# Kernel optimization log

Hardware: AMD Instinct MI355X
Metric: run time of the kernel (lower is better)

The kernel has to match this reference:

```python
"""One layer of a hybrid autoregressive decoder trunk with a Griffin-style gated parallel merge.

x: (BATCH, SEQ, D_MODEL) float32 residual stream -> returns (BATCH, SEQ, D_MODEL).

Per layer:
  n = RMSNorm(h)
  ONE combined input projection n @ w_in, columns partitioned into
    [short-conv B | C | h] [NSA q] [k_cmp v_cmp] [k_sel v_sel] [k_win v_win] [NSA branch gates] [merge gate conv | merge gate attn]
  mixer A: y_a = W_conv_out( B * causal_depthwise_conv3( C * h ) )
  mixer B: native sparse attention (NoPE), GQA 16 q heads / 4 kv heads, three branches
           (compressed blocks, gathered top-k selected blocks, sliding window), each with its own K/V,
           combined per head by sigmoid gates, then W_attn_out
  merged: h = h + W_o( sigmoid(g_a) * y_a + sigmoid(g_b) * y_b )
  h = h + SwiGLU(RMSNorm(h))
Final RMSNorm.
"""
import jax, jax.numpy as jnp
from jax import lax
import numpy as np

D_MODEL = 1024
BATCH = 4
SEQ = 4096
DEPTH = 1

CONV_DIM = 512
CONV_WIDTH = 3
N_HEADS = 16
N_KV_HEADS = 4
HEAD_DIM = 64
GROUP = N_HEADS // N_KV_HEADS
CMP_LEN = 32
CMP_STRIDE = 16
CMP_HIDDEN = 256
SEL_LEN = 64
SEL_TOP = 16
WINDOW = 512
Q_BLOCK = 64
N_NSA_BRANCHES = 3
D_FF = -(-8 * D_MODEL // (3 * 256)) * 256
EPS = 1e-6

Q_COLS = N_HEADS * HEAD_DIM
KV_COLS = N_KV_HEADS * HEAD_DIM
IN_SIZES = (CONV_DIM, CONV_DIM, CONV_DIM, Q_COLS,
            KV_COLS, KV_COLS, KV_COLS, KV_COLS, KV_COLS, KV_COLS,
            N_NSA_BRANCHES * N_HEADS, D_MODEL, D_MODEL)
IN_COLS = sum(IN_SIZES)


def _split_points():
    pts, acc = [], 0
    for s in IN_SIZES[:-1]:
        acc += s
        pts.append(acc)
    return pts


def rmsnorm(x, g):
    xf = x.astype(jnp.float32)
    y = xf * lax.rsqrt(jnp.mean(xf * xf, axis=-1, keepdims=True) + EPS)
    return (y * g.astype(jnp.float32)).astype(x.dtype)


def masked_softmax(s, mask):
    s = jnp.where(mask, s.astype(jnp.float32), -jnp.inf)
    m = jnp.max(s, axis=-1, keepdims=True)
    m = jnp.where(jnp.isfinite(m), m, 0.0)
    e = jnp.exp(s - m)
    return e / jnp.maximum(jnp.sum(e, axis=-1, keepdims=True), 1e-30)


def short_conv_mixer(b_gate, c_gate, h_in, conv_w, w_out):
    S = h_in.shape[1]
    u = c_gate * h_in
    up = jnp.pad(u, ((0, 0), (CONV_WIDTH - 1, 0), (0, 0)))
    conv = sum(up[:, k:k + S, :] * conv_w[k] for k in range(CONV_WIDTH))
    return (b_gate * conv) @ w_out


def compress(kv, pos, w1, w2, n_cmp):
    B = kv.shape[0]
    idx = jnp.arange(n_cmp)[:, None] * CMP_STRIDE + jnp.arange(CMP_LEN)[None, :]
    blk = kv[:, idx] + pos[None, None, :, None, :]
    blk = blk.transpose(0, 3, 1, 2, 4).reshape(B, N_KV_HEADS, n_cmp, CMP_LEN * HEAD_DIM)
    return jax.nn.gelu(blk @ w1) @ w2


def overlap_matrix(n_cmp, n_sel):
    cs = np.arange(n_cmp)[:, None] * CMP_STRIDE
    ss = np.arange(n_sel)[None, :] * SEL_LEN
    ov = np.maximum(0, np.minimum(cs + CMP_LEN, ss + SEL_LEN) - np.maximum(cs, ss))
    return jnp.asarray(ov / CMP_LEN, dtype=jnp.float32)


def nsa_attention(q, k_cmp, v_cmp, k_sel, v_sel, k_win, v_win, overlap, n_top):
    B, _, _, S, _ = q.shape
    n_cmp = k_cmp.shape[2]
    n_sel = k_sel.shape[2]
    scale = HEAD_DIM ** -0.5
    cmp_end = jnp.arange(n_cmp) * CMP_STRIDE + CMP_LEN - 1
    blk_ids = jnp.arange(n_sel)
    bi = jnp.arange(B)[:, None, None]
    hi = jnp.arange(N_KV_HEADS)[None, :, None]

    def block(b):
        q0 = b * Q_BLOCK
        qb = lax.dynamic_slice_in_dim(q, q0, Q_BLOCK, axis=3)
        t = q0 + jnp.arange(Q_BLOCK)
        s = jnp.einsum('bhgqd,bhnd->bhgqn', qb, k_cmp) * scale
        p_cmp = masked_softmax(s, cmp_end[None, :] <= t[:, None])
        o_cmp = jnp.einsum('bhgqn,bhnd->bhgqd', p_cmp.astype(v_cmp.dtype), v_cmp)
        imp = jnp.einsum('bhgqn,nm->bhqm', p_cmp, overlap)
        cur = t // SEL_LEN
        forced = (blk_ids[None, :] == 0) | (blk_ids[None, :] == cur[:, None]) | (blk_ids[None, :] == cur[:, None] - 1)
        imp = jnp.where(forced, jnp.inf, imp)
        imp = jnp.where(blk_ids[None, :] * SEL_LEN <= t[:, None], imp, -jnp.inf)
        top_val, top_idx = lax.top_k(imp, n_top)
        blk_ok = top_val > -jnp.inf
        flat = top_idx.reshape(B, N_KV_HEADS, Q_BLOCK * n_top)
        ks = k_sel[bi, hi, flat].reshape(B, N_KV_HEADS, Q_BLOCK, n_top * SEL_LEN, HEAD_DIM)
        vs = v_sel[bi, hi, flat].reshape(B, N_KV_HEADS, Q_BLOCK, n_top * SEL_LEN, HEAD_DIM)
        kpos = top_idx[..., None] * SEL_LEN + jnp.arange(SEL_LEN)
        smask = (kpos <= t[None, None, :, None, None]) & blk_ok[..., None]
        smask = smask.reshape(B, N_KV_HEADS, Q_BLOCK, n_top * SEL_LEN)
        s = jnp.einsum('bhgqd,bhqkd->bhgqk', qb, ks) * scale
        p = masked_softmax(s, smask[:, :, None])
        o_sel = jnp.einsum('bhgqk,bhqkd->bhgqd', p.astype(vs.dtype), vs)
        kw = lax.dynamic_slice_in_dim(k_win, q0, Q_BLOCK + WINDOW, axis=2)
        vw = lax.dynamic_slice_in_dim(v_win, q0, Q_BLOCK + WINDOW, axis=2)
        wpos = q0 - WINDOW + jnp.arange(Q_BLOCK + WINDOW)
        diff = t[:, None] - wpos[None, :]
        wmask = (diff >= 0) & (diff < WINDOW) & (wpos[None, :] >= 0)
        s = jnp.einsum('bhgqd,bhkd->bhgqk', qb, kw) * scale
        p = masked_softmax(s, wmask)
        o_win = jnp.einsum('bhgqk,bhkd->bhgqd', p.astype(vw.dtype), vw)
        return jnp.stack([o_cmp, o_sel, o_win], axis=0)

    out = lax.map(block, jnp.arange(S // Q_BLOCK))
    out = out.transpose(1, 2, 0, 5, 3, 4, 6)
    return out.reshape(N_NSA_BRANCHES, B, S, N_HEADS, HEAD_DIM)


def setup_inputs(seed: int = 0) -> dict:
    key = jax.random.key(seed)
    ks = jax.random.split(key, 20)
    L = DEPTH
    nrm = lambda k, shape, fan_in: jax.random.normal(k, shape, jnp.float32) * (fan_in ** -0.5)
    gain = lambda k, shape: 1.0 + 0.05 * jax.random.normal(k, shape, jnp.float32)
    return {
        "x": jax.random.normal(ks[0], (BATCH, SEQ, D_MODEL), jnp.float32),
        "w_in": nrm(ks[1], (L, D_MODEL, IN_COLS), D_MODEL),
        "conv_w": nrm(ks[2], (L, CONV_WIDTH, CONV_DIM), CONV_WIDTH),
        "w_conv_out": nrm(ks[3], (L, CONV_DIM, D_MODEL), CONV_DIM),
        "cmp_pos_k": 0.1 * jax.random.normal(ks[4], (L, CMP_LEN, HEAD_DIM), jnp.float32),
        "cmp_w1_k": nrm(ks[5], (L, CMP_LEN * HEAD_DIM, CMP_HIDDEN), CMP_LEN * HEAD_DIM),
        "cmp_w2_k": nrm(ks[6], (L, CMP_HIDDEN, HEAD_DIM), CMP_HIDDEN),
        "cmp_pos_v": 0.1 * jax.random.normal(ks[7], (L, CMP_LEN, HEAD_DIM), jnp.float32),
        "cmp_w1_v": nrm(ks[8], (L, CMP_LEN * HEAD_DIM, CMP_HIDDEN), CMP_LEN * HEAD_DIM),
        "cmp_w2_v": nrm(ks[9], (L, CMP_HIDDEN, HEAD_DIM), CMP_HIDDEN),
        "w_attn_out": nrm(ks[10], (L, Q_COLS, D_MODEL), Q_COLS),
        "w_o": nrm(ks[11], (L, D_MODEL, D_MODEL), D_MODEL),
        "g_mix": gain(ks[12], (L, D_MODEL)),
        "g_ffn": gain(ks[13], (L, D_MODEL)),
        "w_gate": nrm(ks[14], (L, D_MODEL, D_FF), D_MODEL),
        "w_up": nrm(ks[15], (L, D_MODEL, D_FF), D_MODEL),
        "w_down": nrm(ks[16], (L, D_FF, D_MODEL), D_FF),
        "g_final": gain(ks[17], (D_MODEL,)),
    }


def reference(x, w_in, conv_w, w_conv_out, cmp_pos_k, cmp_w1_k, cmp_w2_k, cmp_pos_v, cmp_w1_v, cmp_w2_v,
              w_attn_out, w_o, g_mix, g_ffn, w_gate, w_up, w_down, g_final):
    B, S, _ = x.shape
    n_cmp = (S - CMP_LEN) // CMP_STRIDE + 1
    n_sel = S // SEL_LEN
    n_top = min(SEL_TOP, n_sel)
    overlap = overlap_matrix(n_cmp, n_sel)
    split_pts = _split_points()
    h = x
    for l in range(DEPTH):
        n = rmsnorm(h, g_mix[l])
        proj = n @ w_in[l]
        (b_gate, c_gate, h_conv, q, k_c, v_c, k_s, v_s, k_w, v_w,
         g_br, g_conv, g_attn) = jnp.split(proj, split_pts, axis=-1)
        y_conv = short_conv_mixer(b_gate, c_gate, h_conv, conv_w[l], w_conv_out[l])
        q = q.reshape(B, S, N_KV_HEADS, GROUP, HEAD_DIM).transpose(0, 2, 3, 1, 4)
        kvh = lambda t: t.reshape(B, S, N_KV_HEADS, HEAD_DIM)
        k_cmp = compress(kvh(k_c), cmp_pos_k[l], cmp_w1_k[l], cmp_w2_k[l], n_cmp)
        v_cmp = compress(kvh(v_c), cmp_pos_v[l], cmp_w1_v[l], cmp_w2_v[l], n_cmp)
        selb = lambda t: kvh(t).reshape(B, n_sel, SEL_LEN, N_KV_HEADS, HEAD_DIM).transpose(0, 3, 1, 2, 4)
        winp = lambda t: jnp.pad(kvh(t).transpose(0, 2, 1, 3), ((0, 0), (0, 0), (WINDOW, 0), (0, 0)))
        o_all = nsa_attention(q, k_cmp, v_cmp, selb(k_s), selb(v_s), winp(k_w), winp(v_w), overlap, n_top)
        br_gates = jax.nn.sigmoid(g_br).reshape(B, S, N_NSA_BRANCHES, N_HEADS)
        o = jnp.einsum('bsch,cbshd->bshd', br_gates, o_all).reshape(B, S, Q_COLS)
        y_attn = o @ w_attn_out[l]
        mix = jax.nn.sigmoid(g_conv) * y_conv + jax.nn.sigmoid(g_attn) * y_attn
        h = h + mix @ w_o[l]
        n = rmsnorm(h, g_ffn[l])
        h = h + (jax.nn.silu(n @ w_gate[l]) * (n @ w_up[l])) @ w_down[l]
    return rmsnorm(h, g_final)
```

## Files before the change

### kernel.hip

```cpp
#include <hip/hip_runtime.h>
#include <hip/hip_cooperative_groups.h>
#include <cstdio>
#include <cstdint>
namespace cg = cooperative_groups;

#define LAS __attribute__((address_space(3)))
typedef unsigned short bf16_t;
typedef short bf16x8 __attribute__((ext_vector_type(8)));
typedef short s16x4 __attribute__((ext_vector_type(4)));
typedef float f32x4 __attribute__((ext_vector_type(4)));
typedef float f32x16 __attribute__((ext_vector_type(16)));
typedef unsigned u32x4 __attribute__((ext_vector_type(4)));
typedef unsigned u32x2 __attribute__((ext_vector_type(2)));
typedef float f32x2_t __attribute__((ext_vector_type(2)));
typedef __bf16 bf16x2_t __attribute__((ext_vector_type(2)));

constexpr int MTOK = 16384, DM = 1024, SEQ = 4096, NB = 4;
constexpr int PP = 6400;
constexpr int INCOLS = 6192;
constexpr int C_B = 0, C_C = 512, C_H = 1024, C_Q = 1536, C_KC = 2560, C_VC = 2816, C_KS = 3072, C_VS = 3328, C_KW = 3584, C_VW = 3840,
              C_GBR = 4096, C_GCONV = 4144, C_GATTN = 5168;
constexpr int DFF = 2816;
constexpr float EPS = 1e-6f;
constexpr float LOG2E = 1.4426950408889634f;
// ... 263 lines not shown
                if (++sp > (1u << 20)) { if (lane == 0) __hip_atomic_store(tmo, 1u, __ATOMIC_RELAXED, __HIP_MEMORY_SCOPE_AGENT); break; }
            }
            __builtin_amdgcn_fence(__ATOMIC_ACQUIRE, "agent");
            if (lane == 0) flag[0] = 1u;
        }
        asm volatile("s_waitcnt vmcnt(0) lgkmcnt(0)" ::: "memory"); __builtin_amdgcn_s_barrier(); asm volatile("" ::: "memory");
        if (lane < 32) { const unsigned* sl = xbuf + (size_t)(u.pm * BM + rl) * 4; float tot = 0.f;
#pragma unroll
            for (int t = 0; t < 4; ++t) tot += __uint_as_float(__hip_atomic_load(sl + t, __ATOMIC_RELAXED, __HIP_MEMORY_SCOPE_AGENT));
            S[rl] = __builtin_amdgcn_rsqf(tot * (1.0f / DM) + EPS); }
        asm volatile("s_waitcnt lgkmcnt(0)" ::: "memory"); __builtin_amdgcn_s_barrier(); asm volatile("" ::: "memory");
#pragma unroll
        for (int bj = 0; bj < 2; ++bj) { const int col = u.pn * BM + bj * HALF + wc * 32 + 8 * fq;
            const f32x4 g0 = *(const f32x4*)(gfin + col), g1 = *(const f32x4*)(gfin + col + 4);
#pragma unroll
            for (int ai = 0; ai < 2; ++ai)
#pragma unroll
                for (int m = 0; m < 4; ++m) { const int rl2 = ai * HALF + wr * 64 + m * 16 + fr; const float rs = S[rl2]; const size_t off = (size_t)(u.pm * BM + rl2) * DM + col;
                    *(f32x4*)(out + off) = acc[ai][bj][m][0] * rs * g0; *(f32x4*)(out + off + 4) = acc[ai][bj][m][1] * rs * g1; } }
    } };
}

namespace att {
constexpr int KB0 = 0, VB0 = 16384, IMP = 32768, IMPW = 65, SELM = IMP + 4 * 64 * IMPW * 4, WMASK = SELM + 512, WSF = WMASK + 64, STEPS = WSF + 8 * 32 * 4, QFR = STEPS + 8 * 128, ATT_LDS = QFR + 8 * 4096;
static_assert(ATT_LDS <= 143360, "attention LDS");
#define MFMA32(a, b, c) __builtin_amdgcn_mfma_f32_32x32x16_bf16((a), (b), (c), 0, 0, 0)
__device__ __forceinline__ int crow(int r, int hi) { return (r & 3) + 8 * (r >> 2) + 4 * hi; }
typedef short v4i16_t __attribute__((ext_vector_type(4)));
__device__ __forceinline__ s16x4 vtr(LAS const unsigned char* p) { return __builtin_bit_cast(s16x4, __builtin_amdgcn_ds_read_tr16_b64_v4i16((LAS v4i16_t*)p)); }

struct St { float m, l; f32x16 o0, o1; };

__device__ __forceinline__ void qk_tile(f32x16& p0, f32x16& p1, LAS const unsigned char* kb, LAS const unsigned char* qf, int r, int h) {
    bf16x8 k0[4], k1[4], qv[4];
#pragma unroll
    for (int d0 = 0; d0 < 4; ++d0) { k0[d0] = *(const LAS bf16x8*)(kb + (2 * d0 + h) * 1024 + r * 16); k1[d0] = *(const LAS bf16x8*)(kb + (2 * d0 + h) * 1024 + 512 + r * 16);
        qv[d0] = *(const LAS bf16x8*)(qf + d0 * 1024); }
#pragma unroll
    for (int i = 0; i < 16; ++i) { p0[i] = 0.f; p1[i] = 0.f; }
    __builtin_amdgcn_sched_barrier(0);
#pragma unroll
    for (int d0 = 0; d0 < 4; ++d0) { p0 = MFMA32(k0[d0], qv[d0], p0); p1 = MFMA32(k1[d0], qv[d0], p1); }
}
__device__ __forceinline__ void apply_mask(f32x16& p0, f32x16& p1, unsigned long long allow, int h) {
    if (__all(allow == ~0ull)) return;
    const unsigned long long a = allow >> (4 * h); const unsigned lo = (unsigned)a, hi = (unsigned)(a >> 32);
#pragma unroll
    for (int i = 0; i < 16; ++i) { const int cb = (i & 3) + 8 * (i >> 2);
        p0[i] = ((lo >> cb) & 1u) ? p0[i] : -INFINITY; p1[i] = ((hi >> cb) & 1u) ? p1[i] : -INFINITY; }
}
__device__ __forceinline__ float rowmax32(const f32x16& p0, const f32x16& p1) {
    float a = fmaxf(p0[0], p1[0]);
#pragma unroll
    for (int i = 1; i < 16; ++i) a = fmaxf(a, fmaxf(p0[i], p1[i]));
    return fmaxf(a, __shfl_xor(a, 32));
}
__device__ __forceinline__ void pv_tile(f32x16& o0, f32x16& o1, LAS const unsigned char* vb, const f32x16& p0, const f32x16& p1, int lane, int h) {
    bf16x8 pa[4];
#pragma unroll
    for (int s = 0; s < 4; ++s) { u32x4 w;
#pragma unroll
        for (int j = 0; j < 4; ++j) { const int i0 = 8 * (s & 1) + 2 * j; w[j] = (s < 2) ? pk2(p0[i0], p0[i0 + 1]) : pk2(p1[i0], p1[i0 + 1]); }
        pa[s] = __builtin_bit_cast(bf16x8, w); }
    LAS const unsigned char* vp = vb + ((lane >> 4) & 1) * 32 + (lane & 3) * 8 + (4 * h + ((lane & 15) >> 2)) * 64;
    s16x4 l0[4], h0[4], l1[4], h1[4];
#pragma unroll
    for (int s = 0; s < 4; ++s) { l0[s] = vtr(vp + s * 1024); h0[s] = vtr(vp + s * 1024 + 512); l1[s] = vtr(vp + 4096 + s * 1024); h1[s] = vtr(vp + 4096 + s * 1024 + 512); }
    __builtin_amdgcn_sched_barrier(0);
#pragma unroll
    for (int s = 0; s < 4; ++s) {
        const bf16x8 v0 = (bf16x8){l0[s][0], l0[s][1], l0[s][2], l0[s][3], h0[s][0], h0[s][1], h0[s][2], h0[s][3]};
        const bf16x8 v1 = (bf16x8){l1[s][0], l1[s][1], l1[s][2], l1[s][3], h1[s][0], h1[s][1], h1[s][2], h1[s][3]};
        o0 = MFMA32(pa[s], v0, o0); o1 = MFMA32(pa[s], v1, o1);
    }
}
__device__ __forceinline__ void tile_online(St& st, LAS const unsigned char* kb, LAS const unsigned char* vb, LAS const unsigned char* qr, unsigned long long allow,
                                            LAS float* wsf, int lane, int r, int h) {
    f32x16 p0, p1; qk_tile(p0, p1, kb, qr, r, h); __builtin_amdgcn_sched_barrier(0); apply_mask(p0, p1, allow, h);
    const float rm = rowmax32(p0, p1), mnew = fmaxf(st.m, rm), f = ex2(st.m - mnew); st.m = mnew;
    float ls = 0.f;
#pragma unroll
    for (int i = 0; i < 16; ++i) { p0[i] = ex2(p0[i] - mnew); p1[i] = ex2(p1[i] - mnew); ls += p0[i] + p1[i]; }
    st.l = st.l * f + ls;
    if (__any(f != 1.0f)) {
        if (h == 0) wsf[r] = f;
#pragma unroll
        for (int i = 0; i < 16; ++i) { const float fi = wsf[crow(i, h)]; st.o0[i] *= fi; st.o1[i] *= fi; }
    }
    pv_tile(st.o0, st.o1, vb, p0, p1, lane, h);
}
__device__ __forceinline__ void tile_stats(float& m, float& l, LAS const unsigned char* kb, LAS const unsigned char* qr, unsigned long long allow, int r, int h) {
    f32x16 p0, p1; qk_tile(p0, p1, kb, qr, r, h); __builtin_amdgcn_sched_barrier(0); apply_mask(p0, p1, allow, h);
    const float rm = rowmax32(p0, p1), mnew = fmaxf(m, rm), f = ex2(m - mnew); m = mnew;
    float ls = 0.f;
#pragma unroll
    for (int i = 0; i < 16; ++i) ls += ex2(p0[i] - mnew) + ex2(p1[i] - mnew);
    l = l * f + ls;
}
__device__ __forceinline__ void tile_exact(f32x16& o0, f32x16& o1, float m, float invl, LAS const unsigned char* kb, LAS const unsigned char* vb, LAS const unsigned char* qr,
                                           unsigned long long allow, LAS float* impw  , float& carry, int j, int lane, int r, int h) {
    f32x16 p0, p1; qk_tile(p0, p1, kb, qr, r, h); __builtin_amdgcn_sched_barrier(0); apply_mask(p0, p1, allow, h);
#pragma unroll
    for (int i = 0; i < 16; ++i) { p0[i] = ex2(p0[i] - m) * invl; p1[i] = ex2(p1[i] - m) * invl; }
#pragma unroll
    for (int pos = 0; pos < 8; ++pos) {
        const int half = pos >> 2, r4 = pos & 3;
        const float P0 = half ? p1[4 * r4] : p0[4 * r4], P1 = half ? p1[4 * r4 + 1] : p0[4 * r4 + 1], P2 = half ? p1[4 * r4 + 2] : p0[4 * r4 + 2], P3 = half ? p1[4 * r4 + 3] : p0[4 * r4 + 3];
        const float a = (P0 + P1) + (P2 + 0.5f * P3), b = 0.5f * P3;
        const float bx = __shfl_xor(b, 32);
        const float add = h ? bx : carry;
        impw[16 * j + 2 * pos + h] = a + add;
        carry = bx;
    }
    pv_tile(o0, o1, vb, p0, p1, lane, h);
}

__device__ __forceinline__ void qk_tile_c(f32x16& p0, f32x16& p1, LAS const unsigned char* kb, LAS const unsigned char* qf, const f32x16& c, int r, int h) {
    bf16x8 k0[4], k1[4], qv[4];
#pragma unroll
    for (int d0 = 0; d0 < 4; ++d0) { k0[d0] = *(const LAS bf16x8*)(kb + (2 * d0 + h) * 1024 + r * 16); k1[d0] = *(const LAS bf16x8*)(kb + (2 * d0 + h) * 1024 + 512 + r * 16);
        qv[d0] = *(const LAS bf16x8*)(qf + d0 * 1024); }
    __builtin_amdgcn_sched_barrier(0);
    p0 = MFMA32(k0[0], qv[0], c); p1 = MFMA32(k1[0], qv[0], c);
#pragma unroll
    for (int d0 = 1; d0 < 4; ++d0) { p0 = MFMA32(k0[d0], qv[d0], p0); p1 = MFMA32(k1[d0], qv[d0], p1); }
}
__device__ __forceinline__ unsigned long long lowmask(int n);
__device__ __forceinline__ void soft_pv(St& st, f32x16& x0, f32x16& x1, float cx, LAS const unsigned char* vb, bool first, int kind, int tq,
                                        LAS float* wsf, int lane, int r, int h) {
    if (first) st.m = cx;
    else { const float d = st.m - cx;
        if (__any(d != 0.f)) {
#pragma unroll
            for (int i = 0; i < 16; ++i) { x0[i] -= d; x1[i] -= d; } } }
    if (kind) apply_mask(x0, x1, kind == 1 ? lowmask(tq + 1) : ~lowmask(tq + 1), h);
    const float rm = rowmax32(x0, x1);
    if (first) {
        const float dl = (rm > -INFINITY) ? rm : 0.f; st.m += dl;
#pragma unroll
        for (int i = 0; i < 16; ++i) { x0[i] -= dl; x1[i] -= dl; }
    } else if (__any(rm > 8.0f)) {
        const float dl = fmaxf(rm, 0.f), f = ex2(-dl); st.m += dl; st.l *= f;
        if (h == 0) wsf[r] = f;
#pragma unroll
        for (int i = 0; i < 16; ++i) { x0[i] -= dl; x1[i] -= dl; }
#pragma unroll
        for (int i = 0; i < 16; ++i) { const float fi = wsf[crow(i, h)]; st.o0[i] *= fi; st.o1[i] *= fi; }
    }
    float ls = 0.f;
#pragma unroll
    for (int i = 0; i < 16; ++i) { x0[i] = ex2(x0[i]); x1[i] = ex2(x1[i]); ls += x0[i] + x1[i]; }
    st.l += ls;
    pv_tile(st.o0, st.o1, vb, x0, x1, lane, h);
}
__device__ __forceinline__ unsigned long long lowmask(int n) { return n >= 64 ? ~0ull : ((1ull << n) - 1ull); }

__device__ __forceinline__ void attn_unit(LAS unsigned char* lds, bf16_t* proj, const bf16_t* kcmp, const bf16_t* vcmp, int bh, int qb, int skipw) {
    int tid_ = threadIdx.x; asm volatile("" : "+v"(tid_));
    const int tid = tid_, lane = tid & 63, r = lane & 31, h = lane >> 5, wid = __builtin_amdgcn_readfirstlane(tid >> 6);
    const int b = bh >> 2, hk = bh & 3, g = wid >> 1, tq = (wid & 1) * 32 + r;
    const size_t row = (size_t)b * SEQ + (size_t)qb * 64 + tq;
    const int t = qb * 64 + tq;
    bf16_t* qp = proj + row * PP + C_Q + (hk * 4 + g) * 64;
    LAS unsigned char* qr = lds + QFR + wid * 4096 + lane * 16;
#pragma unroll
    for (int d0 = 0; d0 < 4; ++d0) *(LAS bf16x8*)(qr + d0 * 1024) = *(const bf16x8*)(qp + d0 * 16 + h * 8);
    float gate[3];
#pragma unroll
    for (int c = 0; c < 3; ++c) gate[c] = sigmoidf_(bf2f(proj[row * PP + C_GBR + c * 16 + hk * 4 + g]));
#ifdef GATE2X
    if (GATE2X & 1) gate[0] *= 2.f; if (GATE2X & 2) gate[1] *= 2.f; if (GATE2X & 4) gate[2] *= 2.f;
#endif
#ifdef GATEZ
    if (GATEZ & 1) gate[0] = 0.f; if (GATEZ & 2) gate[1] = 0.f; if (GATEZ & 4) gate[2] = 0.f;
#endif
    LAS float* wsf = (LAS float*)(lds + WSF) + wid * 32;
    LAS float* impw = (LAS float*)(lds + IMP) + (g * 64 + tq) * IMPW;
    const size_t krow = lane, kcol = wid * 8;
    const size_t vrow = 16 * (wid & 3) + (lane >> 2), vcol = 32 * (wid >> 2) + 8 * (lane & 3);
    LAS unsigned char* kst = lds + KB0 + wid * 1024 + lane * 16;
    LAS unsigned char* vst = lds + VB0 + wid * 1024 + lane * 16;
    u32x4 kreg, vreg;
    LAS float* osl = (LAS float*)(lds + IMP + wid * (32 * IMPW * 4)) + lane;
#define LDK(base, pitch) kreg = *(const u32x4*)((base) + krow * (size_t)(pitch) + kcol)
#define LDV(base, pitch) vreg = *(const u32x4*)((base) + vrow * (size_t)(pitch) + vcol)
#define STK(buf) *(LAS u32x4*)(kst + (buf) * 8192) = kreg
#define STV(buf) *(LAS u32x4*)(vst + (buf) * 8192) = vreg
#define KBUF(buf) (lds + KB0 + (buf) * 8192)
#define VBUF(buf) (lds + VB0 + (buf) * 8192)
// ... 40 lines not shown
            if (lane == 0 || lane == qb || lane == qb - 1) v = INFINITY;
            key[i] = (lane <= qb) ? __float_as_uint(fmaxf(v, 0.f)) : 0u; T[i] = 0u; }
#pragma unroll 1
        for (int bb = 30; bb >= 0; --bb) {
#pragma unroll
            for (int i = 0; i < 8; ++i) { const unsigned cand = T[i] | (1u << bb);
                const int c = __popcll(__ballot(key[i] >= cand) & valid); T[i] = (c >= 16) ? cand : T[i]; }
        }
#pragma unroll
        for (int i = 0; i < 8; ++i) { const int q = wid * 8 + i;
            const unsigned long long gt = __ballot(key[i] > T[i]) & valid, eq = __ballot(key[i] == T[i]) & valid;
            const int need = 16 - __popcll(gt);
            const bool pick = ((eq >> lane) & 1ull) && (__popcll(eq & lowmask(lane)) < need);
            const unsigned long long msk = gt | __ballot(pick);
            if (lane == 0) *(LAS unsigned long long*)(lds + SELM + q * 8) = msk;
            wor |= msk; }
        if (lane == 0) *(LAS unsigned long long*)(lds + WMASK + wid * 8) = wor;
    }
    __syncthreads();
    unsigned long long un = 0ull;
#pragma unroll
    for (int w = 0; w < 8; ++w) un |= *(LAS const unsigned long long*)(lds + WMASK + w * 8);
    { const unsigned ulo = __builtin_amdgcn_readfirstlane((unsigned)un), uhi = __builtin_amdgcn_readfirstlane((unsigned)(un >> 32)); un = ((unsigned long long)uhi << 32) | ulo; }
    const unsigned long long mysel = *(LAS const unsigned long long*)(lds + SELM + tq * 8);
    ACCUM_OUT(gate[0], true);
#ifdef PROBE_NOLD
    const bool NOLD = skipw != 0;
#else
    const bool NOLD = false;
#endif
    LAS unsigned char* steps = lds + STEPS + wid * 128;
    const int nsel = __popcll(un), j0w = qb >= 8 ? qb - 8 : 0, nwin = qb - j0w + 1, NS = nsel + nwin;
    if ((un >> lane) & 1ull) steps[__popcll(un & lowmask(lane))] = (unsigned char)lane;
    if (lane < nwin) steps[nsel + lane] = (unsigned char)(0x80 | (j0w + lane));
    {
        const bf16_t* ksb = proj + (size_t)b * SEQ * PP + C_KS + hk * 64;
#define STEP_CODE(s_) ((int)__builtin_amdgcn_readfirstlane((int)steps[(s_)]))
#define KSRC(code) (ksb + (size_t)((code) >> 7) * (C_KW - C_KS) + (size_t)((code) & 127) * 64 * PP)
#define VSRC(code) (ksb + (C_VS - C_KS) + (size_t)((code) >> 7) * (C_VW - C_VS) + (size_t)((code) & 127) * 64 * PP)
        st.m = 0.f; st.l = 0.f;
#pragma unroll
        for (int i = 0; i < 16; ++i) { st.o0[i] = 0.f; st.o1[i] = 0.f; }
        f32x16 pa0, pa1, pb0, pb1; float ca = 0.f, cb = 0.f;
        int code0 = STEP_CODE(0), code1 = NS > 1 ? STEP_CODE(1) : 0;
        LDK(KSRC(code0), PP); LDV(VSRC(code0), PP); STK(0); STV(0);
        if (NS > 1) LDK(KSRC(code1), PP);
        __syncthreads();
        {
          f32x16 cc;
#pragma unroll
          for (int i = 0; i < 16; ++i) cc[i] = 0.f;
          qk_tile_c(pa0, pa1, KBUF(0), qr, cc, r, h); ca = 0.f; }
        if (NS > 1) STK(1);
        __syncthreads();
#define SW_STEP(X0, X1, CX, Y0, Y1, CY, s_) do { \
            const int s = (s_); const int code = STEP_CODE(s); const bool hasn = s + 1 < NS, hasn2 = s + 2 < NS; \
            const int coden = hasn ? STEP_CODE(s + 1) : 0, coden2 = hasn2 ? STEP_CODE(s + 2) : 0; \
            if (hasn2 && !NOLD) LDK(KSRC(coden2), PP); \
            if (hasn && !NOLD) LDV(VSRC(coden), PP); \
            if (hasn) { CY = st.m; \
                const bool en = (coden & 0x80) ? true : (((mysel >> (coden & 127)) & 1ull) != 0ull); const float cv = en ? -st.m : -INFINITY; f32x16 cc; \
                _Pragma("unroll") for (int i = 0; i < 16; ++i) cc[i] = cv; \
                qk_tile_c(Y0, Y1, KBUF((s + 1) & 1), qr, cc, r, h); __builtin_amdgcn_sched_barrier(0); } \
            { const int jj = code & 127; const bool isw = (code & 0x80) != 0; const bool first = (s == 0) || (s == nsel); \
              if (s == nsel) {   \
                  const float lt = st.l + __shfl_xor(st.l, 32); ACCUM_OUT(gate[1] * __builtin_amdgcn_rcpf(fmaxf(lt, 1e-30f)), false); \
                  st.l = 0.f; _Pragma("unroll") for (int i = 0; i < 16; ++i) { st.o0[i] = 0.f; st.o1[i] = 0.f; } } \
              int kind = 0; if (jj == qb) kind = 1; else if (isw && jj == qb - 8) kind = 2; \
              soft_pv(st, X0, X1, CX, VBUF(s & 1), first, kind, tq, wsf, lane, r, h); } \
            if (hasn2 && !NOLD) STK(s & 1); \
            if (hasn && !NOLD) STV((s + 1) & 1); \
            __syncthreads(); } while (0)
#pragma unroll 1
        for (int s2 = 0; s2 < NS; s2 += 2) {
            SW_STEP(pa0, pa1, ca, pb0, pb1, cb, s2);
            if (s2 + 1 < NS) SW_STEP(pb0, pb1, cb, pa0, pa1, ca, s2 + 1);
        }
        const float lt = st.l + __shfl_xor(st.l, 32);
        if (h == 0) wsf[r] = gate[2] * __builtin_amdgcn_rcpf(fmaxf(lt, 1e-30f));
#undef SW_STEP
#undef STEP_CODE
#undef KSRC
#undef VSRC
    }
    {
        bf16_t* ob = proj + ((size_t)b * SEQ + (size_t)qb * 64 + (wid & 1) * 32) * PP + C_Q + (hk * 4 + g) * 64;
        if (!skipw)
#pragma unroll
        for (int i = 0; i < 16; ++i) { const int q = crow(i, h); const float sc = wsf[q];
            const float f0 = osl[(i * 2) * 64] + st.o0[i] * sc, f1 = osl[(i * 2 + 1) * 64] + st.o1[i] * sc;
            ob[(size_t)q * PP + r] = (bf16_t)(pk2(f0, 0.f) & 0xffffu); ob[(size_t)q * PP + 32 + r] = (bf16_t)(pk2(f1, 0.f) & 0xffffu); }
    }
#undef LDK
#undef LDV
#undef STK
#undef STV
#undef KBUF
#undef VBUF
#undef ACCUM_OUT
}
}

__device__ __forceinline__ float wave_sum(float v) {
#pragma unroll
    for (int o = 1; o < 64; o <<= 1) v += __shfl_xor(v, o);
    return v;
}
__device__ __forceinline__ void transpose_item(const float* W, int K, int N, bf16_t* WT, int ldt, int k0, int n0, int drow0, const float* kscale, float cscale, LAS float* scr, int lane) {
#pragma unroll 8
    for (int i = 0; i < 32; ++i) { const int kk = 2 * i + (lane >> 5); const int n = n0 + (lane & 31);
        float v = (n < N) ? W[(size_t)(k0 + kk) * N + n] : 0.f;
        if (kscale) v *= kscale[k0 + kk];
        scr[kk * 33 + (lane & 31)] = v * cscale; }
    asm volatile("s_waitcnt lgkmcnt(0)" ::: "memory");
// ... 269 lines not shown
```

Before: 1.206 ms.

## Rewrite selected/window attention loop as triple-buffered DMA pipeline with interleaved MFMA

Replaces the selected-block and sliding-window attention loop with a run_branch routine. It streams K/V tiles straight into LDS through global_load_lds across three rotating slots, and interleaves the QK^T MFMAs of the next tile with the softmax and PV MFMAs of the current one. Q fragments move from LDS into registers, and the rescale is lazy: it fires only when the row max exceeds a threshold. The two branches now run separately with padded step counts, which adds some dummy tiles and raises register pressure.

Result: faster. 1.177 ms (-2.4%).

```diff
diff --git a/kernel.hip b/kernel.hip
--- a/kernel.hip
+++ b/kernel.hip
@@ -309,7 +309,7 @@
 }
 
 namespace att {
-constexpr int KB0 = 0, VB0 = 16384, IMP = 32768, IMPW = 65, SELM = IMP + 4 * 64 * IMPW * 4, WMASK = SELM + 512, WSF = WMASK + 64, STEPS = WSF + 8 * 32 * 4, QFR = STEPS + 8 * 128, ATT_LDS = QFR + 8 * 4096;
+constexpr int KB0 = 0, VB0 = 24576, IMP = 49152, IMPW = 65, SELM = IMP + 4 * 64 * IMPW * 4, WMASK = SELM + 512, WSF = WMASK + 64, STEPS = WSF + 8 * 32 * 4, ATT_LDS = STEPS + 8 * 128;
 static_assert(ATT_LDS <= 143360, "attention LDS");
 #define MFMA32(a, b, c) __builtin_amdgcn_mfma_f32_32x32x16_bf16((a), (b), (c), 0, 0, 0)
 __device__ __forceinline__ int crow(int r, int hi) { return (r & 3) + 8 * (r >> 2) + 4 * hi; }
@@ -318,11 +318,11 @@
 
 struct St { float m, l; f32x16 o0, o1; };
 
-__device__ __forceinline__ void qk_tile(f32x16& p0, f32x16& p1, LAS const unsigned char* kb, LAS const unsigned char* qf, int r, int h) {
+__device__ __forceinline__ void qk_tile(f32x16& p0, f32x16& p1, LAS const unsigned char* kb, const bf16x8* qf, int r, int h) {
     bf16x8 k0[4], k1[4], qv[4];
 #pragma unroll
     for (int d0 = 0; d0 < 4; ++d0) { k0[d0] = *(const LAS bf16x8*)(kb + (2 * d0 + h) * 1024 + r * 16); k1[d0] = *(const LAS bf16x8*)(kb + (2 * d0 + h) * 1024 + 512 + r * 16);
-        qv[d0] = *(const LAS bf16x8*)(qf + d0 * 1024); }
+        qv[d0] = qf[d0]; }
 #pragma unroll
     for (int i = 0; i < 16; ++i) { p0[i] = 0.f; p1[i] = 0.f; }
     __builtin_amdgcn_sched_barrier(0);
@@ -361,7 +361,7 @@
         o0 = MFMA32(pa[s], v0, o0); o1 = MFMA32(pa[s], v1, o1);
     }
 }
-__device__ __forceinline__ void tile_online(St& st, LAS const unsigned char* kb, LAS const unsigned char* vb, LAS const unsigned char* qr, unsigned long long allow,
+__device__ __forceinline__ void tile_online(St& st, LAS const unsigned char* kb, LAS const unsigned char* vb, const bf16x8* qr, unsigned long long allow,
                                             LAS float* wsf, int lane, int r, int h) {
     f32x16 p0, p1; qk_tile(p0, p1, kb, qr, r, h); __builtin_amdgcn_sched_barrier(0); apply_mask(p0, p1, allow, h);
     const float rm = rowmax32(p0, p1), mnew = fmaxf(st.m, rm), f = ex2(st.m - mnew); st.m = mnew;
@@ -376,7 +376,7 @@
     }
     pv_tile(st.o0, st.o1, vb, p0, p1, lane, h);
 }
-__device__ __forceinline__ void tile_stats(float& m, float& l, LAS const unsigned char* kb, LAS const unsigned char* qr, unsigned long long allow, int r, int h) {
+__device__ __forceinline__ void tile_stats(float& m, float& l, LAS const unsigned char* kb, const bf16x8* qr, unsigned long long allow, int r, int h) {
     f32x16 p0, p1; qk_tile(p0, p1, kb, qr, r, h); __builtin_amdgcn_sched_barrier(0); apply_mask(p0, p1, allow, h);
     const float rm = rowmax32(p0, p1), mnew = fmaxf(m, rm), f = ex2(m - mnew); m = mnew;
     float ls = 0.f;
@@ -384,7 +384,7 @@
     for (int i = 0; i < 16; ++i) ls += ex2(p0[i] - mnew) + ex2(p1[i] - mnew);
     l = l * f + ls;
 }
-__device__ __forceinline__ void tile_exact(f32x16& o0, f32x16& o1, float m, float invl, LAS const unsigned char* kb, LAS const unsigned char* vb, LAS const unsigned char* qr,
+__device__ __forceinline__ void tile_exact(f32x16& o0, f32x16& o1, float m, float invl, LAS const unsigned char* kb, LAS const unsigned char* vb, const bf16x8* qr,
                                            unsigned long long allow, LAS float* impw  , float& carry, int j, int lane, int r, int h) {
     f32x16 p0, p1; qk_tile(p0, p1, kb, qr, r, h); __builtin_amdgcn_sched_barrier(0); apply_mask(p0, p1, allow, h);
 #pragma unroll
@@ -402,11 +402,11 @@
     pv_tile(o0, o1, vb, p0, p1, lane, h);
 }
 
-__device__ __forceinline__ void qk_tile_c(f32x16& p0, f32x16& p1, LAS const unsigned char* kb, LAS const unsigned char* qf, const f32x16& c, int r, int h) {
+__device__ __forceinline__ void qk_tile_c(f32x16& p0, f32x16& p1, LAS const unsigned char* kb, const bf16x8* qf, const f32x16& c, int r, int h) {
     bf16x8 k0[4], k1[4], qv[4];
 #pragma unroll
     for (int d0 = 0; d0 < 4; ++d0) { k0[d0] = *(const LAS bf16x8*)(kb + (2 * d0 + h) * 1024 + r * 16); k1[d0] = *(const LAS bf16x8*)(kb + (2 * d0 + h) * 1024 + 512 + r * 16);
-        qv[d0] = *(const LAS bf16x8*)(qf + d0 * 1024); }
+        qv[d0] = qf[d0]; }
     __builtin_amdgcn_sched_barrier(0);
     p0 = MFMA32(k0[0], qv[0], c); p1 = MFMA32(k1[0], qv[0], c);
 #pragma unroll
@@ -442,6 +442,183 @@
 }
 __device__ __forceinline__ unsigned long long lowmask(int n) { return n >= 64 ? ~0ull : ((1ull << n) - 1ull); }
 
+typedef LAS const char* lds_cptr;
+__device__ __forceinline__ void hs_glds16(const void* gsrc, unsigned lds_dst) { unsigned keep;
+    asm volatile("s_mov_b32 %0, m0\n\ts_mov_b32 m0, %2\n\ts_nop 0\n\tglobal_load_lds_dwordx4 %1, off\n\ts_mov_b32 m0, %0" : "=&s"(keep) : "v"(gsrc), "s"(lds_dst) : "memory"); }
+__device__ __forceinline__ float hs_max3f(float a, float b, float c) { float r; asm("v_max3_f32 %0, %1, %2, %3" : "=v"(r) : "v"(a), "v"(b), "v"(c)); return r; }
+__device__ __forceinline__ float hs_max2f(float a, float b) { float r; asm("v_max_f32_e32 %0, %1, %2" : "=v"(r) : "v"(a), "v"(b)); return r; }
+__device__ __forceinline__ float hs_fadd(float a, float b) { float r; asm("v_add_f32_e32 %0, %1, %2" : "=v"(r) : "v"(a), "v"(b)); return r; }
+__device__ __forceinline__ float hs_fsub(float a, float b) { float r; asm("v_sub_f32_e32 %0, %1, %2" : "=v"(r) : "v"(a), "v"(b)); return r; }
+#define HS_SBAR() __builtin_amdgcn_sched_barrier(0)
+#define HS_WAIT_BAR(N) asm volatile("s_waitcnt vmcnt(" #N ") lgkmcnt(0)\n\ts_barrier" ::: "memory")
+__device__ __forceinline__ void hs_qkt(f32x16& p0, f32x16& p1, const char* Kslot, const bf16x8* qr, const f32x16& negm, int r32, int hi) {
+    const char* kb = Kslot + hi * 1024 + r32 * 16;
+#pragma unroll
+    for (int d0 = 0; d0 < 4; ++d0) {
+        const bf16x8 b0 = *reinterpret_cast<const bf16x8*>(kb + d0 * 2048);
+        const bf16x8 b1 = *reinterpret_cast<const bf16x8*>(kb + d0 * 2048 + 512);
+        if (d0 == 0) { p0 = MFMA32(b0, qr[0], negm); p1 = MFMA32(b1, qr[0], negm); }
+        else { p0 = MFMA32(b0, qr[d0], p0); p1 = MFMA32(b1, qr[d0], p1); } }
+}
+__device__ __forceinline__ void hs_kload8(bf16x8* kf, lds_cptr kp) {
+    kf[0] = *(const LAS bf16x8*)(kp);        kf[1] = *(const LAS bf16x8*)(kp + 512);
+    kf[2] = *(const LAS bf16x8*)(kp + 2048); kf[3] = *(const LAS bf16x8*)(kp + 2560);
+    kf[4] = *(const LAS bf16x8*)(kp + 4096); kf[5] = *(const LAS bf16x8*)(kp + 4608);
+    kf[6] = *(const LAS bf16x8*)(kp + 6144); kf[7] = *(const LAS bf16x8*)(kp + 6656);
+}
+__device__ __forceinline__ void hs_kload2(bf16x8* kf, lds_cptr kp, int j) { kf[2 * j] = *(const LAS bf16x8*)(kp + j * 2048); kf[2 * j + 1] = *(const LAS bf16x8*)(kp + j * 2048 + 512); }
+__device__ __forceinline__ s16x4 hs_vtr(lds_cptr p) { return __builtin_bit_cast(s16x4, __builtin_amdgcn_ds_read_tr16_b64_v4i16((LAS v4i16_t*)p)); }
+__device__ __forceinline__ float hs_rowmax(const f32x16& p0, const f32x16& p1) {
+    float a = hs_max3f(p0[0], p0[1], p1[0]), b = hs_max3f(p0[2], p0[3], p1[1]); a = hs_max3f(a, p1[2], p1[3]);
+#pragma unroll
+    for (int r = 4; r < 16; r += 4) { a = hs_max3f(a, p0[r], p0[r + 1]); b = hs_max3f(b, p0[r + 2], p0[r + 3]); a = hs_max3f(a, p1[r], p1[r + 1]); b = hs_max3f(b, p1[r + 2], p1[r + 3]); }
+    const float m = hs_max2f(a, b);
+    auto rr = __builtin_amdgcn_permlane32_swap(__float_as_uint(m), __float_as_uint(m), false, false);
+    return hs_max2f(__uint_as_float(rr[0]), __uint_as_float(rr[1]));
+}
+__device__ __forceinline__ void hs_pv(f32x16* o, int vb, bf16x8 pa0, bf16x8 pa1, bf16x8 pa2, bf16x8 pa3) {
+#pragma unroll
+    for (int d0 = 0; d0 < 2; ++d0) { s16x4 lo[4], hi[4];
+#pragma unroll
+        for (int ks = 0; ks < 4; ++ks) {
+            asm volatile("ds_read_b64_tr_b16 %0,%1 offset:%c2" : "=&v"(lo[ks]) : "v"(vb), "i"(d0 * 4096 + ks * 1024) : "memory");
+            asm volatile("ds_read_b64_tr_b16 %0,%1 offset:%c2" : "=&v"(hi[ks]) : "v"(vb), "i"(d0 * 4096 + ks * 1024 + 512) : "memory"); }
+        asm volatile("s_waitcnt lgkmcnt(0)" ::: "memory"); HS_SBAR();
+#define HS_PK(k) (bf16x8){lo[k][0], lo[k][1], lo[k][2], lo[k][3], hi[k][0], hi[k][1], hi[k][2], hi[k][3]}
+        o[d0] = MFMA32(pa0, HS_PK(0), o[d0]); o[d0] = MFMA32(pa1, HS_PK(1), o[d0]); o[d0] = MFMA32(pa2, HS_PK(2), o[d0]); o[d0] = MFMA32(pa3, HS_PK(3), o[d0]);
+#undef HS_PK
+    }
+}
+template <int THRL> __device__ __forceinline__ void run_branch(char* shm, const bf16x8* qr, const bf16_t* ksb, LAS const unsigned char* steps, const int NT,
+                                                               const int qb, f32x16* o, float& l_out, const int wid, const int lane) {
+    constexpr int SLOTB = 8192, NSLOT = 3;
+    { unsigned long long p_ = (unsigned long long)ksb; asm volatile("" : "+s"(p_)); ksb = (const bf16_t*)p_; }
+    const int r32 = lane & 31, hi = lane >> 5, tq = (wid & 1) * 32 + r32;
+    const unsigned lds0 = (unsigned)(uintptr_t)shm;
+    LAS const unsigned long long* selp = (LAS const unsigned long long*)((lds_cptr)shm + SELM) + tq;
+    float* wsf = (float*)(shm + WSF) + wid * 32;
+    const size_t koff = (size_t)lane * PP + wid * 8, voff = (size_t)(16 * (wid & 3) + (lane >> 2)) * PP + (wid >> 2) * 32 + (lane & 3) * 8 + (C_VS - C_KS);
+    const unsigned kdst = lds0 + KB0 + wid * 1024, vdst = lds0 + VB0 + wid * 1024;
+#define HS_CODE(t) ((int)__builtin_amdgcn_readfirstlane((int)steps[(t)]))
+#define HS_SRC(c) (ksb + (size_t)(((c) & 0x80) ? (C_KW - C_KS) : 0) + (size_t)(((c) == 0x7f) ? 0 : ((c) & 0x7f)) * 64 * PP)
+#define DMA_K(t, slot) do { const int c_ = HS_CODE(t); hs_glds16(HS_SRC(c_) + koff, (unsigned)__builtin_amdgcn_readfirstlane(kdst + (slot))); } while (0)
+#define DMA_V(t, slot) do { const int c_ = HS_CODE(t); hs_glds16(HS_SRC(c_) + voff, (unsigned)__builtin_amdgcn_readfirstlane(vdst + (slot))); } while (0)
+    const int vb0 = (int)(lds0 + VB0) + ((lane >> 4) & 1) * 32 + (lane & 3) * 8 + (4 * hi + ((lane & 15) >> 2)) * 64;
+    const char* Kbase = shm + KB0; bf16x8 kf[8];
+    const lds_cptr shm3 = (lds_cptr)shm; const lds_cptr kp0 = shm3 + KB0 + hi * 1024 + r32 * 16; const lds_cptr vp0 = shm3 + VB0 + ((lane >> 4) & 1) * 32 + (lane & 3) * 8 + (4 * hi + ((lane & 15) >> 2)) * 64;
+    DMA_K(0, 0); DMA_V(0, 0); DMA_K(1, SLOTB);
+    float mhat = 0.f, l_reg = 0.f; f32x16 negm;
+    { float z = 0.f; asm volatile("" : "+v"(z));
+#pragma unroll
+      for (int i = 0; i < 16; ++i) { o[0][i] = z; o[1][i] = z; negm[i] = z; } }
+    asm volatile("" : "+v"(negm));
+#define CMASK(P0, P1, t) do { const int c_ = HS_CODE(t); const bool isw_ = (c_ & 0x80) != 0; const int jj_ = c_ & 0x7f; \
+        const bool en_ = isw_ ? true : ((c_ != 0x7f) && (((*selp >> (jj_ & 63)) & 1ull) != 0ull)); \
+        if (__any(!en_)) { if (!en_) { _Pragma("unroll") for (int r = 0; r < 16; ++r) { P0[r] = -INFINITY; P1[r] = -INFINITY; } } } \
+        int kind_ = 0; if (c_ != 0x7f) { if (jj_ == qb) kind_ = 1; else if (isw_ && jj_ == qb - 8) kind_ = 2; } \
+        if (kind_) apply_mask(P0, P1, kind_ == 1 ? lowmask(tq + 1) : ~lowmask(tq + 1), hi); } while (0)
+    bool resc = false;
+#define START(P0, P1) do { const float rm = hs_rowmax(P0, P1); resc = false; \
+        { const float dl = (rm > -INFINITY) ? rm : 0.f; mhat = hs_fadd(mhat, dl); \
+          _Pragma("unroll") for (int r = 0; r < 16; ++r) { P0[r] = hs_fsub(P0[r], dl); P1[r] = hs_fsub(P1[r], dl); } \
+          _Pragma("unroll") for (int r = 0; r < 16; ++r) negm[r] = -mhat; asm volatile("" : "+v"(negm)); } \
+        _Pragma("unroll") for (int r = 0; r < 16; ++r) P0[r] = __builtin_amdgcn_exp2f(P0[r]); } while (0)
+#define RESC() do { if (resc) { asm volatile("s_waitcnt lgkmcnt(0)" ::: "memory"); \
+        _Pragma("unroll") for (int d_ = 0; d_ < 2; ++d_) _Pragma("unroll") for (int r = 0; r < 16; ++r) o[d_][r] *= wsf[crow(r, hi)]; } } while (0)
+    f32x16 pA0, pA1, pB0, pB1;
+    int sl_prev = 0, sl_cur = 0, sl_next = SLOTB;
+#define ROT() do { sl_prev = sl_cur; sl_cur = sl_next; sl_next = (sl_next == (NSLOT - 1) * SLOTB) ? 0 : sl_next + SLOTB; } while (0)
+    DMA_K(2, 2 * SLOTB);
+    HS_WAIT_BAR(3);
+    hs_qkt(pA0, pA1, Kbase, qr, negm, r32, hi); asm volatile("s_nop 15\n\ts_nop 7" : "+v"(pA0), "+v"(pA1)); CMASK(pA0, pA1, 0);
+    START(pA0, pA1);
+    _Pragma("unroll") for (int r = 0; r < 16; ++r) pA1[r] = __builtin_amdgcn_exp2f(pA1[r]);
+    HS_WAIT_BAR(0);
+    DMA_K(3, 0); DMA_V(1, SLOTB);
+    ROT();
+    hs_kload8(kf, kp0 + sl_cur);
+    HS_WAIT_BAR(2);
+    s16x4 vlo[8], vhi[8]; u32x4 pw0, pw1, pw2, pw3;
+#define PKW(P, B) pk2(P[B], P[B + 1])
+#define PAF(k) __builtin_bit_cast(bf16x8, pw##k)
+#define VFR(i) (bf16x8){vlo[i][0], vlo[i][1], vlo[i][2], vlo[i][3], vhi[i][0], vhi[i][1], vhi[i][2], vhi[i][3]}
+#define PIN(x) asm volatile("" : "+v"(x))
+#define MX3(a, b, c) __builtin_fmaxf(__builtin_fmaxf((a), (b)), (c))
+#define GAPA(MF, A0, A1, A2, A3, W0, W1, PW) do { MF; sacc += A0; sacc += A1; sacc += A2; sacc += A3; PIN(sacc); W0; W1; PIN(PW); HS_SBAR(); } while (0)
+#define EX(v) __builtin_amdgcn_exp2f(v)
+#define GAPB(MF, X, B) do { MF; X[B] = EX(X[B]); X[B + 1] = EX(X[B + 1]); X[B + 2] = EX(X[B + 2]); X[B + 3] = EX(X[B + 3]); PIN(X); HS_SBAR(); } while (0)
+#define VRD(i) do { vlo[i] = hs_vtr(vp_ + (((i) >> 2) * 4096 + ((i) & 3) * 1024)); vhi[i] = hs_vtr(vp_ + (((i) >> 2) * 4096 + ((i) & 3) * 1024 + 512)); } while (0)
+#define KRD(G, j) do { if (G) { hs_kload2(kf, kp0 + sl_next, j); HS_SBAR(); } } while (0)
+#define STEP(C0, C1, P0, P1, t, GK, GV, GL) do { HS_SBAR(); \
+        const lds_cptr vp_ = vp0 + sl_prev; \
+        VRD(0); HS_SBAR(); float sacc = (P0[0] + P0[1]); \
+        GAPA(C0 = MFMA32(kf[0], qr[0], negm), P0[2], P0[3], P0[4], P0[5],     pw0[0] = PKW(P0, 0), pw0[1] = PKW(P0, 2), pw0); \
+        VRD(4); HS_SBAR(); GAPA(C1 = MFMA32(kf[1], qr[0], negm), P0[6], P0[7], P0[8], P0[9],     pw0[2] = PKW(P0, 4), pw0[3] = PKW(P0, 6), pw0); \
+        VRD(1); HS_SBAR(); GAPA(C0 = MFMA32(kf[2], qr[1], C0),   P0[10], P0[11], P0[12], P0[13], pw1[0] = PKW(P0, 8), pw1[1] = PKW(P0, 10), pw1); \
+        VRD(5); HS_SBAR(); GAPA(C1 = MFMA32(kf[3], qr[1], C1),   P0[14], P0[15], P1[0], P1[1],   pw1[2] = PKW(P0, 12), pw1[3] = PKW(P0, 14), pw1); \
+        VRD(2); HS_SBAR(); GAPA(C0 = MFMA32(kf[4], qr[2], C0),   P1[2], P1[3], P1[4], P1[5],     pw2[0] = PKW(P1, 0), pw2[1] = PKW(P1, 2), pw2); \
+        VRD(6); HS_SBAR(); GAPA(C1 = MFMA32(kf[5], qr[2], C1),   P1[6], P1[7], P1[8], P1[9],     pw2[2] = PKW(P1, 4), pw2[3] = PKW(P1, 6), pw2); \
+        VRD(3); HS_SBAR(); GAPA(C0 = MFMA32(kf[6], qr[3], C0),   P1[10], P1[11], P1[12], P1[13], pw3[0] = PKW(P1, 8), pw3[1] = PKW(P1, 10), pw3); \
+        VRD(7); HS_SBAR(); GAPA(C1 = MFMA32(kf[7], qr[3], C1),   P1[14], P1[15], 0.f, 0.f,       pw3[2] = PKW(P1, 12), pw3[3] = PKW(P1, 14), pw3); \
+        l_reg += sacc; \
+        if (GK) { DMA_K((t) + 3, sl_cur); } if (GV) { DMA_V((t) + 1, sl_next); } \
+        CMASK(C0, C1, t); \
+        { float a = MX3(C0[0], C0[1], C1[0]), b = MX3(C0[2], C0[3], C1[1]); a = MX3(a, C1[2], C1[3]); \
+          _Pragma("unroll") for (int r = 4; r < 16; r += 4) { a = MX3(a, C0[r], C0[r + 1]); b = MX3(b, C0[r + 2], C0[r + 3]); a = MX3(a, C1[r], C1[r + 1]); b = MX3(b, C1[r + 2], C1[r + 3]); } \
+          float rm = __builtin_fmaxf(a, b); { auto rr = __builtin_amdgcn_permlane32_swap(__float_as_uint(rm), __float_as_uint(rm), false, false); rm = __builtin_fmaxf(__uint_as_float(rr[0]), __uint_as_float(rr[1])); } \
+          resc = false; \
+          if (__builtin_expect(__any(rm > (float)THRL), 0)) { const float dl = __builtin_fmaxf(rm, 0.f); mhat += dl; \
+            _Pragma("unroll") for (int r = 0; r < 16; ++r) { C0[r] -= dl; C1[r] -= dl; } \
+            _Pragma("unroll") for (int r = 0; r < 16; ++r) negm[r] = -mhat; asm volatile("" : "+v"(negm)); \
+            const float f = __builtin_amdgcn_exp2f(-dl); l_reg *= f; if (hi == 0) wsf[r32] = f; resc = true; } } \
+        HS_SBAR(); \
+        GAPB(o[0] = MFMA32(PAF(0), VFR(0), o[0]), C0, 0); \
+        GAPB(o[1] = MFMA32(PAF(0), VFR(4), o[1]), C0, 4); \
+        KRD(GL, 0); GAPB(o[0] = MFMA32(PAF(1), VFR(1), o[0]), C0, 8); \
+        KRD(GL, 1); GAPB(o[1] = MFMA32(PAF(1), VFR(5), o[1]), C0, 12); \
+        KRD(GL, 2); GAPB(o[0] = MFMA32(PAF(2), VFR(2), o[0]), C1, 0); \
+        KRD(GL, 3); GAPB(o[1] = MFMA32(PAF(2), VFR(6), o[1]), C1, 4); \
+        GAPB(o[0] = MFMA32(PAF(3), VFR(3), o[0]), C1, 8); \
+        GAPB(o[1] = MFMA32(PAF(3), VFR(7), o[1]), C1, 12); \
+    } while (0)
+    int t = 1;
+    for (; t + 5 < NT; t += 2) {
+        STEP(pB0, pB1, pA0, pA1, t, true, true, true);     HS_WAIT_BAR(2); RESC(); ROT();
+        STEP(pA0, pA1, pB0, pB1, t + 1, true, true, true); HS_WAIT_BAR(2); RESC(); ROT();
+    }
+#define ENDW(tt) do { if ((tt) + 3 < NT) { HS_WAIT_BAR(2); } else if ((tt) + 2 < NT) { HS_WAIT_BAR(1); } else { HS_WAIT_BAR(0); } } while (0)
+    for (; t + 1 < NT; t += 2) {
+        STEP(pB0, pB1, pA0, pA1, t, (t + 3 < NT), (t + 1 < NT), (t + 1 < NT));         ENDW(t);     RESC(); ROT();
+        STEP(pA0, pA1, pB0, pB1, t + 1, (t + 4 < NT), (t + 2 < NT), (t + 2 < NT));     ENDW(t + 1); RESC(); ROT();
+    }
+    STEP(pB0, pB1, pA0, pA1, NT - 1, false, false, false); RESC();
+    { float sacc = pB0[0] + pB0[1]; _Pragma("unroll") for (int r = 2; r < 16; ++r) sacc += pB0[r]; _Pragma("unroll") for (int r = 0; r < 16; ++r) sacc += pB1[r]; l_reg += sacc;
+      pw0 = (u32x4){PKW(pB0, 0), PKW(pB0, 2), PKW(pB0, 4), PKW(pB0, 6)}; pw1 = (u32x4){PKW(pB0, 8), PKW(pB0, 10), PKW(pB0, 12), PKW(pB0, 14)};
+      pw2 = (u32x4){PKW(pB1, 0), PKW(pB1, 2), PKW(pB1, 4), PKW(pB1, 6)}; pw3 = (u32x4){PKW(pB1, 8), PKW(pB1, 10), PKW(pB1, 12), PKW(pB1, 14)};
+      HS_SBAR(); hs_pv(o, vb0 + sl_cur, PAF(0), PAF(1), PAF(2), PAF(3)); }
+    { auto rr = __builtin_amdgcn_permlane32_swap(__float_as_uint(l_reg), __float_as_uint(l_reg), false, false); l_out = __uint_as_float(rr[0]) + __uint_as_float(rr[1]); }
+    asm volatile("s_waitcnt lgkmcnt(0)\n\ts_barrier" ::: "memory");
+#undef PKW
+#undef PAF
+#undef VFR
+#undef PIN
+#undef MX3
+#undef GAPA
+#undef GAPB
+#undef EX
+#undef VRD
+#undef KRD
+#undef STEP
+#undef ENDW
+#undef DMA_K
+#undef DMA_V
+#undef CMASK
+#undef START
+#undef RESC
+#undef ROT
+#undef HS_CODE
+#undef HS_SRC
+}
 __device__ __forceinline__ void attn_unit(LAS unsigned char* lds, bf16_t* proj, const bf16_t* kcmp, const bf16_t* vcmp, int bh, int qb, int skipw) {
     int tid_ = threadIdx.x; asm volatile("" : "+v"(tid_));
     const int tid = tid_, lane = tid & 63, r = lane & 31, h = lane >> 5, wid = __builtin_amdgcn_readfirstlane(tid >> 6);
@@ -449,9 +626,10 @@
     const size_t row = (size_t)b * SEQ + (size_t)qb * 64 + tq;
     const int t = qb * 64 + tq;
     bf16_t* qp = proj + row * PP + C_Q + (hk * 4 + g) * 64;
-    LAS unsigned char* qr = lds + QFR + wid * 4096 + lane * 16;
-#pragma unroll
-    for (int d0 = 0; d0 < 4; ++d0) *(LAS bf16x8*)(qr + d0 * 1024) = *(const bf16x8*)(qp + d0 * 16 + h * 8);
+    bf16x8 qreg[4];
+#pragma unroll
+    for (int d0 = 0; d0 < 4; ++d0) qreg[d0] = *(const bf16x8*)(qp + d0 * 16 + h * 8);
+    const bf16x8* qr = qreg;
     float gate[3];
 #pragma unroll
     for (int c = 0; c < 3; ++c) gate[c] = sigmoidf_(bf2f(proj[row * PP + C_GBR + c * 16 + hk * 4 + g]));
@@ -538,74 +716,45 @@
 #pragma unroll
     for (int w = 0; w < 8; ++w) un |= *(LAS const unsigned long long*)(lds + WMASK + w * 8);
     { const unsigned ulo = __builtin_amdgcn_readfirstlane((unsigned)un), uhi = __builtin_amdgcn_readfirstlane((unsigned)(un >> 32)); un = ((unsigned long long)uhi << 32) | ulo; }
-    const unsigned long long mysel = *(LAS const unsigned long long*)(lds + SELM + tq * 8);
     ACCUM_OUT(gate[0], true);
-#ifdef PROBE_NOLD
-    const bool NOLD = skipw != 0;
-#else
-    const bool NOLD = false;
-#endif
-    LAS unsigned char* steps = lds + STEPS + wid * 128;
-    const int nsel = __popcll(un), j0w = qb >= 8 ? qb - 8 : 0, nwin = qb - j0w + 1, NS = nsel + nwin;
-    if ((un >> lane) & 1ull) steps[__popcll(un & lowmask(lane))] = (unsigned char)lane;
-    if (lane < nwin) steps[nsel + lane] = (unsigned char)(0x80 | (j0w + lane));
-    {
+    {
+        LAS unsigned char* steps = lds + STEPS + wid * 128;
+        const int nsel = __popcll(un), j0w = qb >= 8 ? qb - 8 : 0, nwin = qb - j0w + 1;
+        const int NTs = nsel < 4 ? 4 : ((nsel + 1) & ~1), NTw = nwin < 4 ? 4 : ((nwin + 1) & ~1);
+        if ((un >> lane) & 1ull) steps[__popcll(un & lowmask(lane))] = (unsigned char)lane;
+        if (lane >= nsel && lane < NTs) steps[lane] = (unsigned char)0x7f;
+        if (lane < NTw) steps[64 + lane] = (unsigned char)(lane < nwin ? (0x80 | (j0w + lane)) : 0x7f);
         const bf16_t* ksb = proj + (size_t)b * SEQ * PP + C_KS + hk * 64;
-#define STEP_CODE(s_) ((int)__builtin_amdgcn_readfirstlane((int)steps[(s_)]))
-#define KSRC(code) (ksb + (size_t)((code) >> 7) * (C_KW - C_KS) + (size_t)((code) & 127) * 64 * PP)
-#define VSRC(code) (ksb + (C_VS - C_KS) + (size_t)((code) >> 7) * (C_VW - C_VS) + (size_t)((code) & 127) * 64 * PP)
-        st.m = 0.f; st.l = 0.f;
-#pragma unroll
-        for (int i = 0; i < 16; ++i) { st.o0[i] = 0.f; st.o1[i] = 0.f; }
-        f32x16 pa0, pa1, pb0, pb1; float ca = 0.f, cb = 0.f;
-        int code0 = STEP_CODE(0), code1 = NS > 1 ? STEP_CODE(1) : 0;
-        LDK(KSRC(code0), PP); LDV(VSRC(code0), PP); STK(0); STV(0);
-        if (NS > 1) LDK(KSRC(code1), PP);
-        __syncthreads();
+        char* shm = (char*)lds;
+        f32x16 ob[2]; float lt;
+        run_branch<8>(shm, qr, ksb, steps, NTs, qb, ob, lt, wid, lane);
         {
-          f32x16 cc;
-#pragma unroll
-          for (int i = 0; i < 16; ++i) cc[i] = 0.f;
-          qk_tile_c(pa0, pa1, KBUF(0), qr, cc, r, h); ca = 0.f; }
-        if (NS > 1) STK(1);
-        __syncthreads();
-#define SW_STEP(X0, X1, CX, Y0, Y1, CY, s_) do { \
-            const int s = (s_); const int code = STEP_CODE(s); const bool hasn = s + 1 < NS, hasn2 = s + 2 < NS; \
-            const int coden = hasn ? STEP_CODE(s + 1) : 0, coden2 = hasn2 ? STEP_CODE(s + 2) : 0; \
-            if (hasn2 && !NOLD) LDK(KSRC(coden2), PP); \
-            if (hasn && !NOLD) LDV(VSRC(coden), PP); \
-            if (hasn) { CY = st.m; \
-                const bool en = (coden & 0x80) ? true : (((mysel >> (coden & 127)) & 1ull) != 0ull); const float cv = en ? -st.m : -INFINITY; f32x16 cc; \
-                _Pragma("unroll") for (int i = 0; i < 16; ++i) cc[i] = cv; \
-                qk_tile_c(Y0, Y1, KBUF((s + 1) & 1), qr, cc, r, h); __builtin_amdgcn_sched_barrier(0); } \
-            { const int jj = code & 127; const bool isw = (code & 0x80) != 0; const bool first = (s == 0) || (s == nsel); \
-              if (s == nsel) {   \
-                  const float lt = st.l + __shfl_xor(st.l, 32); ACCUM_OUT(gate[1] * __builtin_amdgcn_rcpf(fmaxf(lt, 1e-30f)), false); \
-                  st.l = 0.f; _Pragma("unroll") for (int i = 0; i < 16; ++i) { st.o0[i] = 0.f; st.o1[i] = 0.f; } } \
-              int kind = 0; if (jj == qb) kind = 1; else if (isw && jj == qb - 8) kind = 2; \
-              soft_pv(st, X0, X1, CX, VBUF(s & 1), first, kind, tq, wsf, lane, r, h); } \
-            if (hasn2 && !NOLD) STK(s & 1); \
-            if (hasn && !NOLD) STV((s + 1) & 1); \
-            __syncthreads(); } while (0)
-#pragma unroll 1
-        for (int s2 = 0; s2 < NS; s2 += 2) {
-            SW_STEP(pa0, pa1, ca, pb0, pb1, cb, s2);
-            if (s2 + 1 < NS) SW_STEP(pb0, pb1, cb, pa0, pa1, ca, s2 + 1);
-        }
-        const float lt = st.l + __shfl_xor(st.l, 32);
-        if (h == 0) wsf[r] = gate[2] * __builtin_amdgcn_rcpf(fmaxf(lt, 1e-30f));
-#undef SW_STEP
-#undef STEP_CODE
-#undef KSRC
-#undef VSRC
-    }
-    {
-        bf16_t* ob = proj + ((size_t)b * SEQ + (size_t)qb * 64 + (wid & 1) * 32) * PP + C_Q + (hk * 4 + g) * 64;
+            int t2 = threadIdx.x; asm volatile("" : "+v"(t2));
+            const int lane2 = t2 & 63, r2 = lane2 & 31, h2 = lane2 >> 5, wid2 = __builtin_amdgcn_readfirstlane(t2 >> 6), g2 = wid2 >> 1, tq2 = (wid2 & 1) * 32 + r2;
+            LAS float* wsf2 = (LAS float*)(lds + WSF) + wid2 * 32; LAS float* osl2 = (LAS float*)(lds + IMP + wid2 * (32 * IMPW * 4)) + lane2;
+            const float g1 = sigmoidf_(bf2f(proj[((size_t)b * SEQ + (size_t)qb * 64 + tq2) * PP + C_GBR + 1 * 16 + hk * 4 + g2]));
+            if (h2 == 0) wsf2[r2] = g1 * __builtin_amdgcn_rcpf(fmaxf(lt, 1e-30f));
+#pragma unroll
+            for (int i = 0; i < 16; ++i) { const float sc = wsf2[crow(i, h2)]; osl2[(i * 2) * 64] += ob[0][i] * sc; osl2[(i * 2 + 1) * 64] += ob[1][i] * sc; }
+        }
+        {
+            int t3 = threadIdx.x; asm volatile("" : "+v"(t3));
+            run_branch<8>(shm, qr, ksb, steps + 64, NTw, qb, ob, lt, __builtin_amdgcn_readfirstlane(t3 >> 6), t3 & 63);
+        }
+        st.o0 = ob[0]; st.o1 = ob[1]; st.l = lt;
+    }
+    {
+        int t2 = threadIdx.x; asm volatile("" : "+v"(t2));
+        const int lane2 = t2 & 63, r2 = lane2 & 31, h2 = lane2 >> 5, wid2 = __builtin_amdgcn_readfirstlane(t2 >> 6), g2 = wid2 >> 1, tq2 = (wid2 & 1) * 32 + r2;
+        LAS float* wsf2 = (LAS float*)(lds + WSF) + wid2 * 32; LAS float* osl2 = (LAS float*)(lds + IMP + wid2 * (32 * IMPW * 4)) + lane2;
+        const float g3 = sigmoidf_(bf2f(proj[((size_t)b * SEQ + (size_t)qb * 64 + tq2) * PP + C_GBR + 2 * 16 + hk * 4 + g2]));
+        if (h2 == 0) wsf2[r2] = g3 * __builtin_amdgcn_rcpf(fmaxf(st.l, 1e-30f));
+        bf16_t* ob2 = proj + ((size_t)b * SEQ + (size_t)qb * 64 + (wid2 & 1) * 32) * PP + C_Q + (hk * 4 + g2) * 64;
         if (!skipw)
 #pragma unroll
-        for (int i = 0; i < 16; ++i) { const int q = crow(i, h); const float sc = wsf[q];
-            const float f0 = osl[(i * 2) * 64] + st.o0[i] * sc, f1 = osl[(i * 2 + 1) * 64] + st.o1[i] * sc;
-            ob[(size_t)q * PP + r] = (bf16_t)(pk2(f0, 0.f) & 0xffffu); ob[(size_t)q * PP + 32 + r] = (bf16_t)(pk2(f1, 0.f) & 0xffffu); }
+        for (int i = 0; i < 16; ++i) { const int q = crow(i, h2); const float sc = wsf2[q];
+            const float f0 = osl2[(i * 2) * 64] + st.o0[i] * sc, f1 = osl2[(i * 2 + 1) * 64] + st.o1[i] * sc;
+            ob2[(size_t)q * PP + r2] = (bf16_t)(pk2(f0, 0.f) & 0xffffu); ob2[(size_t)q * PP + 32 + r2] = (bf16_t)(pk2(f1, 0.f) & 0xffffu); }
     }
 #undef LDK
 #undef LDV
```
